# Kernel tuning notes

Hardware: AMD Instinct MI355X
Metric: run time of the kernel (lower is better)

The kernel has to match this reference:

```python
import functools
import jax, jax.numpy as jnp
from jax import lax

D_MODEL = 1024
BATCH = 8
SEQ = 2048
DEPTH = 1
DEC_BATCH = 128
DEC_SEQ = 4
PAST_LEN = 8192
PAGE_SIZE = 128

RET_HEADS = 4
RET_DK = 128
RET_DV = 256
RET_CHUNK = 128
MLA_HEADS = 8
MLA_Q_LORA = 384
MLA_KV_LORA = 256
MLA_D_NOPE = 128
MLA_D_ROPE = 64
MLA_D_V = 128
MLA_Q_BLOCK = 128
N_MEM = 256
X_HEADS = 4
X_HD = 64
N_BRANCH = 3
D_FF = -(-8 * D_MODEL // (3 * 256)) * 256
ROPE_BASE = 10000.0
RMS_EPS = 1e-6
IN_SIZES = (RET_HEADS * RET_DK, RET_HEADS * RET_DK, RET_HEADS * RET_DV, RET_HEADS * RET_DV,
            MLA_Q_LORA, MLA_KV_LORA, MLA_D_ROPE, X_HEADS * X_HD, N_BRANCH * D_MODEL)
D_IN = (2 * RET_HEADS * RET_DK + 2 * RET_HEADS * RET_DV + MLA_Q_LORA + MLA_KV_LORA
        + MLA_D_ROPE + X_HEADS * X_HD + N_BRANCH * D_MODEL)


def rms_norm(x, g):
    xf = x.astype(jnp.float32)
    y = xf * lax.rsqrt(jnp.mean(xf * xf, axis=-1, keepdims=True) + RMS_EPS)
    return (y * g.astype(jnp.float32)).astype(x.dtype)


def rope(x, pos):
    half = x.shape[-1] // 2
    inv = ROPE_BASE ** (-jnp.arange(half, dtype=jnp.float32) / half)
    ang = pos.astype(jnp.float32)[:, None] * inv[None, :]
    cos, sin = jnp.cos(ang)[:, None, :], jnp.sin(ang)[:, None, :]
    xf = x.astype(jnp.float32)
    x1, x2 = xf[..., :half], xf[..., half:]
    return jnp.concatenate([x1 * cos - x2 * sin, x1 * sin + x2 * cos], axis=-1).astype(x.dtype)


def split_cols(z):
    out, off = [], 0
    for n in IN_SIZES:
        out.append(z[..., off:off + n])
        off += n
    return out


def ret_log_gamma():
    return jnp.log1p(-jnp.exp2(-5.0 - jnp.arange(RET_HEADS, dtype=jnp.float32)))


def retention_chunk(q, k, v, s):
    L = q.shape[2]
    lg = ret_log_gamma()
    i = jnp.arange(L, dtype=jnp.float32)
    diff = i[:, None] - i[None, :]
    decay = jnp.where(diff[None] >= 0, jnp.exp(jnp.maximum(diff, 0.0)[None] * lg[:, None, None]), 0.0)
    q_dec = jnp.exp((i[None, :] + 1.0) * lg[:, None])
    k_dec = jnp.exp((L - 1.0 - i[None, :]) * lg[:, None])
    inner = jnp.einsum('bhid,bhjd->bhij', q, k) * decay
    o = (jnp.einsum('bhij,bhje->bhie', inner, v)
         + jnp.einsum('bhid,bhde->bhie', q * q_dec[None, :, :, None], s))
    s_new = (s * jnp.exp(L * lg)[None, :, None, None]
             + jnp.einsum('bhjd,bhje->bhde', k * k_dec[None, :, :, None], v))
    return o, s_new


def retention_prompt(q, k, v):
    b, S = q.shape[:2]
    nc = S // RET_CHUNK

    def to_chunks(t):
        return t.reshape(b, nc, RET_CHUNK, RET_HEADS, t.shape[-1]).transpose(1, 0, 3, 2, 4)

    def step(s, xs):
        qc, kc, vc = xs
        o, s = retention_chunk(qc, kc, vc, s)
        return s, o

    s0 = jnp.zeros((b, RET_HEADS, RET_DK, RET_DV), jnp.float32)
    s_fin, o = lax.scan(step, s0, (to_chunks(q), to_chunks(k), to_chunks(v)))
    o = o.transpose(1, 0, 3, 2, 4).reshape(b, S, RET_HEADS, RET_DV)
    return o, s_fin


def retention_sample(q, k, v, s0):
    tr = lambda t: t.transpose(0, 2, 1, 3)
    o, s = retention_chunk(tr(q), tr(k), tr(v), s0)
    return tr(o), s


def mla_prompt_attend(q_lat, q_pe, ckv, kpe):
    b, S = q_lat.shape[:2]
    nb = S // MLA_Q_BLOCK
    scale = (MLA_D_NOPE + MLA_D_ROPE) ** -0.5
    kpos = jnp.arange(S)

    def blk(xs):
        ql, qp, start = xs
        s = jnp.einsum('bqhl,bkl->bhqk', ql, ckv) + jnp.einsum('bqhr,bkr->bhqk', qp, kpe)
        qpos = start + jnp.arange(MLA_Q_BLOCK)
        mask = kpos[None, :] <= qpos[:, None]
        s = jnp.where(mask, s.astype(jnp.float32) * scale, -jnp.inf)
        p = jax.nn.softmax(s, axis=-1).astype(ckv.dtype)
        return jnp.einsum('bhqk,bkl->bqhl', p, ckv)

    def to_blocks(t):
        return t.reshape(b, nb, MLA_Q_BLOCK, *t.shape[2:]).swapaxes(0, 1)

    o = lax.map(blk, (to_blocks(q_lat), to_blocks(q_pe), jnp.arange(nb) * MLA_Q_BLOCK))
    return o.swapaxes(0, 1).reshape(b, S, MLA_HEADS, MLA_KV_LORA)


def mla_sample_attend(q_lat, q_pe, ckv_new, kpe_new, ckv_past, kpe_past):
    T = q_lat.shape[1]
    P = ckv_past.shape[1]
    scale = (MLA_D_NOPE + MLA_D_ROPE) ** -0.5
    s_past = (jnp.einsum('bqhl,bkl->bhqk', q_lat, ckv_past)
              + jnp.einsum('bqhr,bkr->bhqk', q_pe, kpe_past)).astype(jnp.float32) * scale
    s_new = (jnp.einsum('bqhl,bkl->bhqk', q_lat, ckv_new)
             + jnp.einsum('bqhr,bkr->bhqk', q_pe, kpe_new)).astype(jnp.float32) * scale
    causal = jnp.arange(T)[None, :] <= jnp.arange(T)[:, None]
    s_new = jnp.where(causal, s_new, -jnp.inf)
    p = jax.nn.softmax(jnp.concatenate([s_past, s_new], axis=-1), axis=-1)
    p_past = p[..., :P].astype(ckv_past.dtype)
    p_new = p[..., P:].astype(ckv_new.dtype)
    return (jnp.einsum('bhqk,bkl->bqhl', p_past, ckv_past)
            + jnp.einsum('bhqk,bkl->bqhl', p_new, ckv_new))


def mem_kv(mem, p):
    b, m, _ = mem.shape
    mn = rms_norm(mem, p['norm_mem'])
    k = (mn @ p['w_mem_k']).reshape(b, m, X_HEADS, X_HD)
    v = (mn @ p['w_mem_v']).reshape(b, m, X_HEADS, X_HD)
    return k, v


def mem_attend(q, mk, mv):
    s = jnp.einsum('bshd,bmhd->bhsm', q, mk).astype(jnp.float32) * (X_HD ** -0.5)
    p = jax.nn.softmax(s, axis=-1).astype(mv.dtype)
    return jnp.einsum('bhsm,bmhd->bshd', p, mv)


def decoder_layer(x, pos, mem_k, mem_v, p, ret_fn, mla_fn):
    b, s, _ = x.shape
    u = rms_norm(x, p['norm_mix_pre'])
    rq, rk, rv, rg, cq, ckv, kpe, xq, gates = split_cols(u @ p['w_in'])

    rq = rope(rq.reshape(b, s, RET_HEADS, RET_DK), pos).astype(jnp.float32)
    rk = rope(rk.reshape(b, s, RET_HEADS, RET_DK), pos).astype(jnp.float32) * (RET_DK ** -0.5)
    rv = rv.reshape(b, s, RET_HEADS, RET_DV).astype(jnp.float32)
    o_ret, ret_state = ret_fn(rq, rk, rv)
    o_ret = o_ret * lax.rsqrt(jnp.mean(o_ret * o_ret, axis=-1, keepdims=True) + RMS_EPS)
    o_ret = (jax.nn.silu(rg.astype(jnp.float32)) * o_ret.reshape(b, s, RET_HEADS * RET_DV)).astype(x.dtype)
    a_ret = o_ret @ p['w_ret_o']

    cq = rms_norm(cq, p['norm_q_lat'])
    q = (cq @ p['w_uq']).reshape(b, s, MLA_HEADS, MLA_D_NOPE + MLA_D_ROPE)
    q_nope, q_pe = q[..., :MLA_D_NOPE], rope(q[..., MLA_D_NOPE:], pos)
    q_lat = jnp.einsum('bshd,hld->bshl', q_nope, p['w_uk'])
    ckv = rms_norm(ckv, p['norm_kv_lat'])
    kpe = rope(kpe[:, :, None, :], pos)[:, :, 0, :]
    o_lat = mla_fn(q_lat, q_pe, ckv, kpe)
    o_mla = jnp.einsum('bshl,hld->bshd', o_lat, p['w_uv']).reshape(b, s, MLA_HEADS * MLA_D_V)
    a_mla = o_mla @ p['w_mla_o']

    o_x = mem_attend(xq.reshape(b, s, X_HEADS, X_HD), mem_k, mem_v).reshape(b, s, X_HEADS * X_HD)
    a_x = o_x @ p['w_x_o']

    g = jax.nn.sigmoid(gates.astype(jnp.float32)).reshape(b, s, N_BRANCH, D_MODEL)
    mixed = (g[:, :, 0] * a_ret + g[:, :, 1] * a_mla + g[:, :, 2] * a_x).astype(x.dtype)
    h = x + rms_norm(mixed @ p['w_out'], p['norm_mix_post'])
    f = rms_norm(h, p['norm_ffn_pre'])
    f = (jax.nn.silu(f @ p['w_ffn_gate']) * (f @ p['w_ffn_up'])) @ p['w_ffn_down']
    y = h + rms_norm(f, p['norm_ffn_post'])
    return y, ret_state, ckv, kpe


def setup_inputs(seed: int = 0) -> dict:
    key = jax.random.key(seed)
    ks = jax.random.split(key, 32)
    n_pages = PAST_LEN // PAGE_SIZE
    n_used = DEC_BATCH * n_pages
    n_pool = n_used + max(1, n_used // 4)

    def nrm(i, shape, scale=1.0):
        return jax.random.normal(ks[i], shape, jnp.float32) * scale

    def gain(i, n):
        return 1.0 + nrm(i, (DEPTH, n), 0.05)

    page_table = jax.random.permutation(ks[5], n_pool)[:n_used].reshape(DEC_BATCH, n_pages).astype(jnp.int32)
    return {
        'x_prompt': nrm(0, (BATCH, SEQ, D_MODEL)),
        'x_sample': nrm(1, (DEC_BATCH, DEC_SEQ, D_MODEL)),
        'mem_prompt': nrm(2, (BATCH, N_MEM, D_MODEL)),
        'cache_ckv': nrm(3, (DEPTH, n_pool, PAGE_SIZE, MLA_KV_LORA)),
        'cache_kpe': nrm(4, (DEPTH, n_pool, PAGE_SIZE, MLA_D_ROPE)),
        'page_table': page_table,
        'state_ret': nrm(6, (DEPTH, DEC_BATCH, RET_HEADS, RET_DK, RET_DV), 0.5),
        'cache_mem_k': nrm(7, (DEPTH, DEC_BATCH, N_MEM, X_HEADS, X_HD)),
        'cache_mem_v': nrm(8, (DEPTH, DEC_BATCH, N_MEM, X_HEADS, X_HD)),
        'norm_mix_pre': gain(9, D_MODEL),
        'norm_mix_post': gain(10, D_MODEL),
        'norm_ffn_pre': gain(11, D_MODEL),
        'norm_ffn_post': gain(12, D_MODEL),
        'norm_mem': gain(13, D_MODEL),
        'norm_q_lat': gain(14, MLA_Q_LORA),
        'norm_kv_lat': gain(15, MLA_KV_LORA),
        'w_in': nrm(16, (DEPTH, D_MODEL, D_IN), D_MODEL ** -0.5),
        'w_uq': nrm(17, (DEPTH, MLA_Q_LORA, MLA_HEADS * (MLA_D_NOPE + MLA_D_ROPE)), MLA_Q_LORA ** -0.5),
        'w_uk': nrm(18, (DEPTH, MLA_HEADS, MLA_KV_LORA, MLA_D_NOPE), MLA_KV_LORA ** -0.5),
        'w_uv': nrm(19, (DEPTH, MLA_HEADS, MLA_KV_LORA, MLA_D_V), MLA_KV_LORA ** -0.5),
        'w_mem_k': nrm(20, (DEPTH, D_MODEL, X_HEADS * X_HD), D_MODEL ** -0.5),
        'w_mem_v': nrm(21, (DEPTH, D_MODEL, X_HEADS * X_HD), D_MODEL ** -0.5),
        'w_ret_o': nrm(22, (DEPTH, RET_HEADS * RET_DV, D_MODEL), (RET_HEADS * RET_DV) ** -0.5),
        'w_mla_o': nrm(23, (DEPTH, MLA_HEADS * MLA_D_V, D_MODEL), (MLA_HEADS * MLA_D_V) ** -0.5),
        'w_x_o': nrm(24, (DEPTH, X_HEADS * X_HD, D_MODEL), (X_HEADS * X_HD) ** -0.5),
        'w_out': nrm(25, (DEPTH, D_MODEL, D_MODEL), D_MODEL ** -0.5),
        'w_ffn_gate': nrm(26, (DEPTH, D_MODEL, D_FF), D_MODEL ** -0.5),
        'w_ffn_up': nrm(27, (DEPTH, D_MODEL, D_FF), D_MODEL ** -0.5),
        'w_ffn_down': nrm(28, (DEPTH, D_FF, D_MODEL), D_FF ** -0.5),
    }


def reference(x_prompt, x_sample, mem_prompt, cache_ckv, cache_kpe, page_table, state_ret,
              cache_mem_k, cache_mem_v, norm_mix_pre, norm_mix_post, norm_ffn_pre, norm_ffn_post,
              norm_mem, norm_q_lat, norm_kv_lat, w_in, w_uq, w_uk, w_uv, w_mem_k, w_mem_v,
              w_ret_o, w_mla_o, w_x_o, w_out, w_ffn_gate, w_ffn_up, w_ffn_down):
    db = x_sample.shape[0]
    past_len = page_table.shape[1] * cache_ckv.shape[2]
    pos_p = jnp.arange(x_prompt.shape[1])
    pos_s = past_len + jnp.arange(x_sample.shape[1])

    y_prompt, y_sample = x_prompt, x_sample
# ... rest of the reference not shown
```

## Files before the change

kernel.hip:

```cpp
#include <hip/hip_runtime.h>
#include <cstdio>
#include <cstdint>

#ifndef PROBE_DUP
#define PROBE_DUP -1
#endif
#ifndef PROBE_SUB
#define PROBE_SUB 0xff
#endif
#ifndef MK_ONE_LAUNCH
#define MK_ONE_LAUNCH 1
#endif

#define LAS __attribute__((address_space(3)))
#define GAS __attribute__((address_space(1)))
#define DI __device__ __forceinline__
typedef float f32x4 __attribute__((ext_vector_type(4)));
typedef __bf16 bf16x2_t __attribute__((ext_vector_type(2)));
typedef float f32x2_t __attribute__((ext_vector_type(2)));
DI unsigned cvtpk(float lo, float hi) { f32x2_t v = {lo, hi}; bf16x2_t b = __builtin_convertvector(v, bf16x2_t); return __builtin_bit_cast(unsigned, b); }

namespace {
constexpr int DM = 1024, NB = 8, SEQ = 2048, NP = NB * SEQ, DB = 128, DS = 4, NS = DB * DS, NT = NP + NS;
constexpr int PAST = 8192, PAGE = 128, NPAGES = PAST / PAGE;
// ... 1027 lines not shown
struct QMla { const float* ql; const float* qp; DI float operator()(int d) const { return d < KVL ? ql[d] : qp[d - KVL]; } };
DI void rms_row(const float* x, const float* g, float* o, int n, int lane) {
    float s = 0.f;
    for (int i = lane; i < n; i += 64) { const float v = x[i]; s += v * v; }
    const float r = rsqrtf(wave_sum(s) / (float)n + EPS);
    for (int i = lane; i < n; i += 64) o[i] = x[i] * r * g[i];
}

DI void rms_row_bf16(const float* x, const float* g, bf16_t* o, int n, int lane) {
    float s = 0.f;
    for (int i = lane; i < n; i += 64) { const float v = x[i]; s += v * v; }
    const float r = rsqrtf(wave_sum(s) / (float)n + EPS);
    for (int i = lane; i < n; i += 64) o[i] = f2bf(x[i] * r * g[i]);
}
#define GEMM_PHASE(EPI, ...) pg8::gemm_phase<EPI, pg8::StaticOrder, true, true>(__VA_ARGS__)
#define GEMM_SPLIT(...) pg8::gemm_phase<pg8::EpiPart, pg8::SplitOrder, true, true>(__VA_ARGS__)
__global__ void __launch_bounds__(NTHREADS, 2) fwd_kernel(Args args) {
    extern __shared__ __attribute__((aligned(16))) unsigned char lds_raw[];
    LAS unsigned char* ldsb = (LAS unsigned char*)lds_raw;
    LAS float* lds = (LAS float*)ldsb;
    volatile LAS unsigned* MISC = (volatile LAS unsigned*)(ldsb + MISC_OFF);
    const int tid = threadIdx.x, lane = tid & 63, wave = tid >> 6;
    const int G = gridDim.x, bid = blockIdx.x;
    const int gw = bid * NWAVES + wave, NGW = G * NWAVES;
    unsigned char* ws = args.ws;
    float* out = args.out;
    const int lo = args.ph_lo, hi = args.ph_hi;

    if (tid < 64) MISC[tid] = 0u;
    __syncthreads();
    XcdBarrier bar; bar.bar = (unsigned*)(ws + WS_CTL) + CW_BAR; bar.x = 0; bar.st = MISC;
    if (hi - lo > 1) bar = xcd_barrier_post((unsigned*)(ws + WS_CTL) + CW_BAR, MISC);
#define IN(k) (lo <= (k) && (k) < hi)
#define SEAM(k) do { if (IN(k) && IN((k) + 1)) xcd_barrier(bar); } while (0)

#define x_prompt ((const float*)(args.in[0]))
#define x_sample ((const float*)(args.in[1]))
#define mem_prompt ((const float*)(args.in[2]))
#define cache_ckv ((const float*)(args.in[3]))
#define cache_kpe ((const float*)(args.in[4]))
#define page_table ((const int*)args.in[5])
#define state_ret ((const float*)(args.in[6]))
#define cache_mem_k ((const float*)(args.in[7]))
#define cache_mem_v ((const float*)(args.in[8]))
#define g_mix_pre ((const float*)(args.in[9]))
#define g_mix_post ((const float*)(args.in[10]))
#define g_ffn_pre ((const float*)(args.in[11]))
#define g_ffn_post ((const float*)(args.in[12]))
#define g_mem ((const float*)(args.in[13]))
#define g_qlat ((const float*)(args.in[14]))
#define g_kvlat ((const float*)(args.in[15]))
#define w_in ((const float*)(args.in[16]))
#define w_uq ((const float*)(args.in[17]))
#define w_uk ((const float*)(args.in[18]))
#define w_uv ((const float*)(args.in[19]))
#define w_mem_k ((const float*)(args.in[20]))
#define w_mem_v ((const float*)(args.in[21]))
#define w_ret_o ((const float*)(args.in[22]))
#define w_mla_o ((const float*)(args.in[23]))
#define w_x_o ((const float*)(args.in[24]))
#define w_out ((const float*)(args.in[25]))
#define w_gate ((const float*)(args.in[26]))
#define w_up ((const float*)(args.in[27]))
#define w_down ((const float*)(args.in[28]))
#define COSA ((float*)(ws + WS_COSA))
#define SINA ((float*)(ws + WS_SINA))
// ... 40 lines not shown
#define CQNb ((bf16_t*)(ws + WS_CQNB))
#define ORETNb ((bf16_t*)(ws + WS_ORETNB))
#define OMLAb ((bf16_t*)(ws + WS_OMLAB))
#define OXb ((bf16_t*)(ws + WS_OXB))
#define MIXb ((bf16_t*)(ws + WS_MIXB))
#define Fb ((bf16_t*)(ws + WS_FB))
#define ACTb ((bf16_t*)(ws + WS_ACTB))
#define WukT ((bf16_t*)(ws + WS_WUK_T))
#define WuvT ((bf16_t*)(ws + WS_WUV_T))
#define CKVNb ((bf16_t*)(ws + WS_CKVNB))
#define KPERb ((bf16_t*)(ws + WS_KPERB))
#define XQb ((bf16_t*)(ws + WS_XQB))
#define MKb ((bf16_t*)(ws + WS_MKB))
#define MVT ((bf16_t*)(ws + WS_MVT))
#define KN ((bf16_t*)(ws + WS_KN))
#define VT ((bf16_t*)(ws + WS_VT))
#define Qb ((bf16_t*)(ws + WS_QB))
#define RQt ((bf16_t*)(ws + WS_RQT))
#define RKt ((bf16_t*)(ws + WS_RKT))
#define RKtT ((bf16_t*)(ws + WS_RKTT))
#define RVT ((bf16_t*)(ws + WS_RVT))
#define UT ((float*)(ws + WS_UT))
#define SPT ((bf16_t*)(ws + WS_SPT))
#define QPEb ((bf16_t*)(ws + WS_QPEB))
#define WukB ((bf16_t*)(ws + WS_WUKB))
#define PART ((float*)(ws + WS_PART))
#define SGb ((bf16_t*)(ws + WS_SGB))
#define SRGb ((bf16_t*)(ws + WS_SRGB))
#define T0b ((bf16_t*)(ws + WS_T0B))
#define T1b ((bf16_t*)(ws + WS_T1B))
#define QLATb ((bf16_t*)(ws + WS_QLATB))
#define PO ((float*)(ws + WS_PO))
#define PML ((float*)(ws + WS_PML))
    if (IN(0)) {
        for (int i = bid * NTHREADS + tid; i < NPOS * 64 + NPOS * 32; i += G * NTHREADS) {
            const bool a = i < NPOS * 64; const int j = a ? i : i - NPOS * 64; const int half = a ? 64 : 32;
            const int p = j / half, f = j % half; const int pos = p < SEQ ? p : PAST + (p - SEQ);
            const float inv = powf(10000.0f, -(float)f / (float)half);
            const float ang = (float)pos * inv;
            double rev = (double)ang * 0.15915494309189535; rev -= floor(rev);
            const float r = (float)rev;
            const float sn = __builtin_amdgcn_sinf(r), cs = __builtin_amdgcn_cosf(r);
            if (a) { COSA[j] = cs; SINA[j] = sn; } else { COSB[j] = cs; SINB[j] = sn; }
        }
#pragma unroll 1
        for (int pass = 0; pass < 2; ++pass) {
            const int nrows = pass ? NB * NMEM : NT; const float* gsrc = pass ? g_mem : g_mix_pre; bf16_t* dst = pass ? MNb : Ub;
            f32x4 a[4];
#define P0_SRC(r_) (pass ? mem_prompt + (size_t)(r_) * DM : (r_) < NP ? x_prompt + (size_t)(r_) * DM : x_sample + (size_t)((r_) - NP) * DM)
#define P0_LOAD(r_, A_) do { const float* s_ = P0_SRC(r_); _Pragma("unroll") for (int j_ = 0; j_ < 4; ++j_) A_[j_] = *(const f32x4*)(s_ + 4 * lane + 256 * j_); } while (0)
            int row = gw;
            if (row < nrows) P0_LOAD(row, a);
#pragma unroll 1
            for (; row < nrows; row += NGW) {
                f32x4 an[4]; const int nr = row + NGW;
                if (nr < nrows) P0_LOAD(nr, an);
                float ss = 0.f;
#pragma unroll
                for (int j = 0; j < 4; ++j) ss += a[j][0] * a[j][0] + a[j][1] * a[j][1] + a[j][2] * a[j][2] + a[j][3] * a[j][3];
                const float r = rsqrtf(wave_sum(ss) * (1.f / DM) + EPS);
#pragma unroll
                for (int j = 0; j < 4; ++j) { const f32x4 v = a[j] * r * *(const f32x4*)(gsrc + 4 * lane + 256 * j); *(u32x2_t*)(dst + (size_t)row * DM + 4 * lane + 256 * j) = (u32x2_t){cvtpk(v[0], v[1]), cvtpk(v[2], v[3])}; }
#pragma unroll
                for (int j = 0; j < 4; ++j) a[j] = an[j];
            }
#undef P0_LOAD
#undef P0_SRC
        }
        {
            LAS float* scr = lds + wave * (64 * 33);
            int rot = 0;
            transpose_w(w_in, 1024, DIN, WinT, 1024, 0, scr, gw, NGW, lane, rot);
            for (int i = bid * NTHREADS + tid; i < (ZLD - DIN) * 1024 / 2; i += G * NTHREADS) ((unsigned*)(WinT + (size_t)DIN * 1024))[i] = 0u;
            for (int i = bid * NTHREADS + tid; i < MH * KVL * DNOPE / 4; i += G * NTHREADS) { const f32x4 v = *(const f32x4*)(w_uk + 4 * (size_t)i); *(u32x2_t*)(WukB + 4 * (size_t)i) = (u32x2_t){cvtpk(v[0], v[1]), cvtpk(v[2], v[3])}; }
            transpose_w(w_mem_k, 1024, 256, WmkvT, 1024, 0, scr, gw, NGW, lane, rot);
            transpose_w(w_mem_v, 1024, 256, WmkvT, 1024, 256, scr, gw, NGW, lane, rot);
            transpose_w(w_uq, QL, 1536, WuqT, QL, 0, scr, gw, NGW, lane, rot);
            transpose_w(w_ret_o, 1024, 1024, WcatT, CATLD, 0, scr, gw, NGW, lane, rot);
            transpose_w(w_mla_o, 1024, 1024, WcatT + 1024, CATLD, 0, scr, gw, NGW, lane, rot);
            transpose_w(w_x_o, 256, 1024, WcatT + 2048, CATLD, 0, scr, gw, NGW, lane, rot);
            transpose_w(w_out, 1024, 1024, WoT, 1024, 0, scr, gw, NGW, lane, rot);
            transpose_w(w_gate, 1024, DFF, WguT, 1024, 0, scr, gw, NGW, lane, rot, 2);
            transpose_w(w_up, 1024, DFF, WguT, 1024, 1, scr, gw, NGW, lane, rot, 2);
            transpose_w(w_down, DFF, 1024, WdT, DFF, 0, scr, gw, NGW, lane, rot);
            for (int hh = 0; hh < MH; ++hh) { transpose_w(w_uk + (size_t)hh * KVL * DNOPE, KVL, DNOPE, WukT, KVL, hh * DNOPE, scr, gw, NGW, lane, rot);
                                              transpose_w(w_uv + (size_t)hh * KVL * DVH, KVL, DVH, WuvT, KVL, hh * DVH, scr, gw, NGW, lane, rot); }
        }
    }
    SEAM(0);
    if (IN(1)) {
        static_assert(WS_MNB == WS_UB + (size_t)NT * 1024 * 2 && WS_WMKV_T == WS_WIN_T + (size_t)ZLD * 1024 * 2, "P1 stacks Ub|MNb and WinT|WmkvT");
        { pg8::Gemm g{Ub, WinT, NT + NB * NMEM, ZLD + 512, 1024, 1024, 1024}; pg8::P1Order S; S.init(G, bid); pg8::EpiP1 E{Zb, ZLD, out + O_MKP, out + O_MVP, SRGb, SGb, C_RG, C_G};
          pg8::gemm_phase<pg8::EpiP1, pg8::P1Order, true, true>(ldsb, g, S, E); }
        __syncthreads();
        { pg8::Gemm g{WinT + (size_t)C_RV * 1024, Ub, 1024, NP, 1024, 1024, 1024}; pg8::StaticOrder S; S.init(1024, NP, G, bid); pg8::EpiBf16S E{RVT, NT};
          GEMM_PHASE(pg8::EpiBf16S, ldsb, g, S, E); }
    }
    SEAM(1);
    if (IN(2)) {
        constexpr int KTP = 520;
        LAS bf16_t* Kt = (LAS bf16_t*)ldsb;
        const int ntile = NP / 64, nwork = ntile + (NS + 63) / 64;
        for (int wk = bid; wk < nwork; wk += G) {
            const bool prompt = wk < ntile; const int row_base = prompt ? wk * 64 : NP + (wk - ntile) * 64;
            __syncthreads();
            {
                const int hq = lane >> 4, f4 = (lane & 15) * 4;
                u32x2_t q1, q2, k1, k2, cv, p1, p2; u32x4_t cq8; f32x4 ca, sa, cb, sb; int p;
#define P2_LOAD(r_, Q1_, Q2_, K1_, K2_, CQ_, CV_, P1_, P2_, CA_, SA_, CB_, SB_, P_) do { const bf16_t* z_ = Zb + (size_t)(row_base + (r_)) * ZLD; P_ = pos_index(row_base + (r_)); \
                Q1_ = *(const u32x2_t*)(z_ + C_RQ + hq * RDK + f4); Q2_ = *(const u32x2_t*)(z_ + C_RQ + hq * RDK + 64 + f4); K1_ = *(const u32x2_t*)(z_ + C_RK + hq * RDK + f4); K2_ = *(const u32x2_t*)(z_ + C_RK + hq * RDK + 64 + f4); \
                CQ_ = (u32x4_t){0u, 0u, 0u, 0u}; if (lane < 48) CQ_ = *(const u32x4_t*)(z_ + C_CQ + 8 * lane); CV_ = *(const u32x2_t*)(z_ + C_CKV + 4 * lane); \
                P1_ = (u32x2_t){0u, 0u}; P2_ = P1_; CB_ = (f32x4){0.f, 0.f, 0.f, 0.f}; SB_ = CB_; \
                if (lane < 8) { P1_ = *(const u32x2_t*)(z_ + C_KPE + 4 * lane); P2_ = *(const u32x2_t*)(z_ + C_KPE + 32 + 4 * lane); CB_ = *(const f32x4*)(COSB + P_ * 32 + 4 * lane); SB_ = *(const f32x4*)(SINB + P_ * 32 + 4 * lane); } \
                CA_ = *(const f32x4*)(COSA + P_ * 64 + f4); SA_ = *(const f32x4*)(SINA + P_ * 64 + f4); } while (0)
#define BLO(x_) __builtin_bit_cast(float, (x_) << 16)
#define BHI(x_) __builtin_bit_cast(float, (x_) & 0xffff0000u)
                int r = wave;
                P2_LOAD(r, q1, q2, k1, k2, cq8, cv, p1, p2, ca, sa, cb, sb, p);
                for (; r < 64; r += NWAVES) {
                    u32x2_t q1n, q2n, k1n, k2n, cvn, p1n, p2n; u32x4_t cq8n; f32x4 can, san, cbn, sbn; int pn;
                    if (r + NWAVES < 64) P2_LOAD(r + NWAVES, q1n, q2n, k1n, k2n, cq8n, cvn, p1n, p2n, can, san, cbn, sbn, pn);
                    const int row = row_base + r; const int il = p & 127;
                    {
                        const float x1q[4] = {BLO(q1.x), BHI(q1.x), BLO(q1.y), BHI(q1.y)}, x2q[4] = {BLO(q2.x), BHI(q2.x), BLO(q2.y), BHI(q2.y)};
                        const float x1k[4] = {BLO(k1.x), BHI(k1.x), BLO(k1.y), BHI(k1.y)}, x2k[4] = {BLO(k2.x), BHI(k2.x), BLO(k2.y), BHI(k2.y)};
                        const float sc = 0.08838834764831845f;
                        float oq1[4], oq2[4], ok1[4], ok2[4];
#pragma unroll
                        for (int e = 0; e < 4; ++e) { oq1[e] = x1q[e] * ca[e] - x2q[e] * sa[e]; oq2[e] = x1q[e] * sa[e] + x2q[e] * ca[e];
                            ok1[e] = (x1k[e] * ca[e] - x2k[e] * sa[e]) * sc; ok2[e] = (x1k[e] * sa[e] + x2k[e] * ca[e]) * sc; }
                        if (prompt) {
                            const float fq = __expf((float)(il - 127) * lg_gamma(hq)), fk = 1.f / fq;
// ... 20 lines not shown
                    {
                        const float v_[4] = {BLO(cv.x), BHI(cv.x), BLO(cv.y), BHI(cv.y)};
                        const float rr = rsqrtf(wave_sum(v_[0] * v_[0] + v_[1] * v_[1] + v_[2] * v_[2] + v_[3] * v_[3]) * (1.f / KVL) + EPS);
                        const f32x4 g0 = *(const f32x4*)(g_kvlat + 4 * lane); const f32x4 o_ = {v_[0] * rr * g0[0], v_[1] * rr * g0[1], v_[2] * rr * g0[2], v_[3] * rr * g0[3]};
                        float* ockv = row < NP ? out + O_CKVP + (size_t)row * KVL : out + O_CKVS + (size_t)(row - NP) * KVL;
                        *(f32x4*)(ockv + 4 * lane) = o_; *(f32x4*)(CKVN + (size_t)row * KVL + 4 * lane) = o_;
                        *(u32x2_t*)(CKVNb + (size_t)row * KVL + 4 * lane) = (u32x2_t){cvtpk(o_[0], o_[1]), cvtpk(o_[2], o_[3])};
                    }
                    if (lane < 8) {
                        const float x1[4] = {BLO(p1.x), BHI(p1.x), BLO(p1.y), BHI(p1.y)}, x2[4] = {BLO(p2.x), BHI(p2.x), BLO(p2.y), BHI(p2.y)};
                        f32x4 o1, o2;
#pragma unroll
                        for (int e = 0; e < 4; ++e) { o1[e] = x1[e] * cb[e] - x2[e] * sb[e]; o2[e] = x1[e] * sb[e] + x2[e] * cb[e]; }
                        *(f32x4*)(KPER + (size_t)row * DROPE + 4 * lane) = o1; *(f32x4*)(KPER + (size_t)row * DROPE + 32 + 4 * lane) = o2;
                        float* okpe = row < NP ? out + O_KPEP + (size_t)row * DROPE : out + O_KPES + (size_t)(row - NP) * DROPE;
                        *(f32x4*)(okpe + 4 * lane) = o1; *(f32x4*)(okpe + 32 + 4 * lane) = o2;
                        *(u32x2_t*)(KPERb + (size_t)row * DROPE + 4 * lane) = (u32x2_t){cvtpk(o1[0], o1[1]), cvtpk(o1[2], o1[3])}; *(u32x2_t*)(KPERb + (size_t)row * DROPE + 32 + 4 * lane) = (u32x2_t){cvtpk(o2[0], o2[1]), cvtpk(o2[2], o2[3])};
                    }
                    q1 = q1n; q2 = q2n; k1 = k1n; k2 = k2n; cq8 = cq8n; cv = cvn; p1 = p1n; p2 = p2n; ca = can; sa = san; cb = cbn; sb = sbn; p = pn;
                }
#undef P2_LOAD
            }
            __syncthreads();
            if (prompt) {
#pragma unroll 2
                for (int i = 0; i < 8; ++i) { const int pc = tid + i * NTHREADS, f = pc >> 3, k8 = pc & 7;
                    const LAS bf16_t* c = Kt + (8 * k8) * KTP + f;
                    pg8::u32x4 o; o.x = (unsigned)c[0] | ((unsigned)c[KTP] << 16); o.y = (unsigned)c[2 * KTP] | ((unsigned)c[3 * KTP] << 16);
                    o.z = (unsigned)c[4 * KTP] | ((unsigned)c[5 * KTP] << 16); o.w = (unsigned)c[6 * KTP] | ((unsigned)c[7 * KTP] << 16);
                    *(pg8::u32x4*)(RKtT + (size_t)f * NP + row_base + 8 * k8) = o; }
            }
        }
    }
    if (IN(2)) {
        for (int i = bid * NTHREADS + tid; i < NB * NMEM * 256; i += G * NTHREADS) { MKb[i] = f2bf(out[O_MKP + i]);
            const int f = i / (NB * NMEM), r = i - f * (NB * NMEM); MVT[i] = f2bf(out[O_MVP + (size_t)r * 256 + f]); }
    }
    SEAM(2);
    if (IN(3)) { pg8::Gemm g{CQNb, WuqT, NT, 1536, QL, QL, QL}; pg8::StaticOrder S; S.init(NT, 1536, G, bid); pg8::EpiBf16S E{Qb, 1536};
        GEMM_PHASE(pg8::EpiBf16S, ldsb, g, S, E);
        __syncthreads();
        { pg8::Gemm g2{CKVNb, WukT, NP, 1024, KVL, KVL, KVL}; pg8::StaticOrder S2; S2.init(NP, 1024, G, bid); pg8::EpiBf16S E2{KN, 1024}; GEMM_PHASE(pg8::EpiBf16S, ldsb, g2, S2, E2); }
        __syncthreads();
        { pg8::Gemm g3{WuvT, CKVNb, 1024, NP, KVL, KVL, KVL}; pg8::StaticOrder S3; S3.init(1024, NP, G, bid); pg8::EpiBf16S E3{VT, NP}; GEMM_PHASE(pg8::EpiBf16S, ldsb, g3, S3, E3); }
        ret_state_phase(ldsb, RVT, RKtT, UT, bid, G); }
    SEAM(3);
    if (IN(4)) {
        for (int idx = bid * NTHREADS + tid; idx < NB * RH * 8192; idx += G * NTHREADS) {
            const int bh = idx >> 13, e = (idx & 8191) * 4; const float g128 = __expf(128.f * lg_gamma(bh & 3));
            f32x4 u[16];
#pragma unroll
            for (int c = 0; c < 16; ++c) u[c] = __builtin_nontemporal_load((const f32x4*)(UT + (size_t)(bh * 16 + c) * 32768 + e));
            f32x4 sp = {0.f, 0.f, 0.f, 0.f}, S = sp;
#pragma unroll
            for (int c = 0; c < 16; ++c) { *(u32x2_t*)(SPT + (size_t)(bh * 16 + c) * 32768 + e) = (u32x2_t){cvtpk(sp[0], sp[1]), cvtpk(sp[2], sp[3])}; S = sp + u[c]; sp = S * g128; }
            const int dv = e >> 7, dk = e & 127; float* o_ = out + O_RETP + (size_t)bh * 32768 + (size_t)dk * RDV + dv;
            o_[0] = S[0]; o_[RDV] = S[1]; o_[2 * RDV] = S[2]; o_[3 * RDV] = S[3];
        }
        {
            const int hd = lane >> 3, f4 = (lane & 7) * 4;
            u32x2_t x1, x2; f32x4 cb, sb;
#define P4_LOAD(r_, X1_, X2_, C_, S_) do { const bf16_t* q_ = Qb + (size_t)(r_) * 1536 + hd * DQH + DNOPE + f4; X1_ = *(const u32x2_t*)q_; X2_ = *(const u32x2_t*)(q_ + 32); \
            const int p_ = pos_index(r_); C_ = *(const f32x4*)(COSB + p_ * 32 + f4); S_ = *(const f32x4*)(SINB + p_ * 32 + f4); } while (0)
            int row = gw;
            if (row < NT) P4_LOAD(row, x1, x2, cb, sb);
            for (; row < NT; row += NGW) {
                u32x2_t x1n, x2n; f32x4 cbn, sbn; const int nr = row + NGW;
                if (nr < NT) P4_LOAD(nr, x1n, x2n, cbn, sbn);
                const float a0 = __builtin_bit_cast(float, x1.x << 16), a1 = __builtin_bit_cast(float, x1.x & 0xffff0000u), a2 = __builtin_bit_cast(float, x1.y << 16), a3 = __builtin_bit_cast(float, x1.y & 0xffff0000u);
                const float b0 = __builtin_bit_cast(float, x2.x << 16), b1 = __builtin_bit_cast(float, x2.x & 0xffff0000u), b2 = __builtin_bit_cast(float, x2.y << 16), b3 = __builtin_bit_cast(float, x2.y & 0xffff0000u);
                bf16_t* o_ = QPEb + (size_t)row * 512 + hd * DROPE + f4;
                *(u32x2_t*)o_ = (u32x2_t){cvtpk(a0 * cb[0] - b0 * sb[0], a1 * cb[1] - b1 * sb[1]), cvtpk(a2 * cb[2] - b2 * sb[2], a3 * cb[3] - b3 * sb[3])};
                *(u32x2_t*)(o_ + 32) = (u32x2_t){cvtpk(a0 * sb[0] + b0 * cb[0], a1 * sb[1] + b1 * cb[1]), cvtpk(a2 * sb[2] + b2 * cb[2], a3 * sb[3] + b3 * cb[3])};
                x1 = x1n; x2 = x2n; cb = cbn; sb = sbn;
            }
#undef P4_LOAD
        }
        for (int wt = gw; wt < MH * 16 * 2; wt += NGW) {
            const int lh = wt & 1, rb = (wt >> 1) & 15, head = wt >> 5; const int l31 = lane & 31, h8 = lane >> 5;
            f32x16 acc[4];
#pragma unroll
            for (int k_ = 0; k_ < 4; ++k_)
#pragma unroll
                for (int i = 0; i < 16; ++i) acc[k_][i] = 0.f;
            const bf16_t* ap = Qb + ((size_t)NP + 32 * rb + l31) * 1536 + head * DQH + 8 * h8;
            const bf16_t* bp = WukB + ((size_t)head * KVL + 128 * lh + l31) * DNOPE + 8 * h8;
#pragma unroll
            for (int s_ = 0; s_ < 8; ++s_) { const bf16x8 a = *(const bf16x8*)(ap + 16 * s_);
#pragma unroll
                for (int k_ = 0; k_ < 4; ++k_) { const bf16x8 b_ = *(const bf16x8*)(bp + (size_t)(32 * k_) * DNOPE + 16 * s_); acc[k_] = MFMA32(a, b_, acc[k_]); } }
#pragma unroll
            for (int k_ = 0; k_ < 4; ++k_)
#pragma unroll
                for (int i = 0; i < 16; ++i) QLATb[(size_t)(32 * rb + crow(i, h8)) * 2048 + head * KVL + 128 * lh + 32 * k_ + l31] = f2bf(acc[k_][i]);
        }
    }
    SEAM(4);
    if (IN(5)) {
        auto compute_units = [&]() __attribute__((always_inline)) {
        if (args.sub & 2) for (int it = bid; it < NB * MH * 4; it += G) {
            const int pr = __builtin_amdgcn_readfirstlane(it & 3), hh = __builtin_amdgcn_readfirstlane((it >> 2) & 7), b = __builtin_amdgcn_readfirstlane(it >> 5);
#pragma unroll 1
            for (int half = 0; half < 2; ++half) { const int qb = __builtin_amdgcn_readfirstlane(half ? pr : 7 - pr); const size_t row0 = (size_t)b * SEQ + qb * 256;
                SrcMlaP src{KN, KPERb, VT, Qb, QPEb, b, hh, row0};
                flash_unit<192, 128, true>(ldsb, src, qb * 256, 4 * (qb + 1), CATb + row0 * CATLD + 1024 + hh * DVH, CATLD, 0.07216878364870322f * 1.4426950408889634f); }
        }
        if (args.sub & 4) ret_out_phase(ldsb, RQt, RKt, RVT, SPT, ORET, bid, G);
        if (args.sub & 16) for (int it = bid; it < NB * XH * 8; it += G) {
            const int qb = __builtin_amdgcn_readfirstlane(it & 7), hh = __builtin_amdgcn_readfirstlane((it >> 3) & 3), b = __builtin_amdgcn_readfirstlane(it >> 5); const size_t row0 = (size_t)b * SEQ + qb * 256;
            SrcMemP src{MKb, MVT, Zb + C_XQ, b, hh, row0};
            flash_unit<64, 64, false>(ldsb, src, 0, 4, CATb + row0 * CATLD + 2048 + hh * XHD, CATLD, 0.125f * 1.4426950408889634f);
        }
        };
        const bool compute_first = ((bid >> 3) & 1) != 0;
        if (compute_first) compute_units();
        if (args.sub & 1) for (int it = bid; it < DB * MS_NSPLIT; it += G) { const int split = __builtin_amdgcn_readfirstlane(it % MS_NSPLIT), b = __builtin_amdgcn_readfirstlane(it / MS_NSPLIT);
            mla_sample_unit(ldsb, cache_ckv, cache_kpe, page_table, QLATb, QPEb, PO, PML, b, split, 0.07216878364870322f * 1.4426950408889634f); }
        if (args.sub & 8) for (int it = bid; it < DB * RH; it += G) {
            const int h = it & 3, b = it >> 2; const float lg = lg_gamma(h);
            const float* s0 = state_ret + (size_t)it * RDK * RDV;
            float* so = out + O_RETS + (size_t)it * RDK * RDV;
            LAS float* inner = lds;
            LAS float* qk = lds + 16;
            LAS float* vls = lds + 1040;
            LAS float* red = lds + 2064;
            f32x4 sv[16], vv[4];
#pragma unroll
            for (int r = 0; r < 16; ++r) sv[r] = __builtin_nontemporal_load((const f32x4*)(s0 + (size_t)(wave + 8 * r) * RDV + 4 * lane));
#pragma unroll
            for (int j = 0; j < DS; ++j) { const u32x2_t t_ = *(const u32x2_t*)(Zb + ((size_t)NP + b * DS + j) * ZLD + C_RV + h * RDV + 4 * lane); vv[j] = (f32x4){BLO(t_.x), BHI(t_.x), BLO(t_.y), BHI(t_.y)}; }
            __syncthreads();
// ... 45 lines not shown
#pragma unroll
                for (int q = 0; q < 4; ++q) { float a = kv[0] * qr[q][0] + kv[1] * qr[q][1] + kv[2] * qr[q][2] + kv[3] * qr[q][3];
                    a += __shfl_xor(a, 1); a += __shfl_xor(a, 2); a += __shfl_xor(a, 4); a += __shfl_xor(a, 8); pq[q] = a; }
                if ((lane & 15) == 0) {
#pragma unroll
                    for (int q = 0; q < 4; ++q) sc[(q * 4 + (lane >> 4)) * 256 + key] = pq[q] * (0.125f * 1.4426950408889634f); } }
            __syncthreads();
            for (int rr = wave * 2; rr < wave * 2 + 2; ++rr) {
                f32x4 v = *(LAS f32x4*)(sc + rr * 256 + 4 * lane);
                const float mx = wave_max(fmaxf(fmaxf(v[0], v[1]), fmaxf(v[2], v[3])));
#pragma unroll
                for (int e = 0; e < 4; ++e) v[e] = __builtin_amdgcn_exp2f(v[e] - mx);
                const float inv = 1.f / wave_sum(v[0] + v[1] + v[2] + v[3]);
                *(LAS f32x4*)(sc + rr * 256 + 4 * lane) = v * inv; }
            __syncthreads();
            f32x4 acc[4];
#pragma unroll
            for (int q = 0; q < 4; ++q) acc[q] = (f32x4){0.f, 0.f, 0.f, 0.f};
#pragma unroll 8
            for (int kk = 0; kk < 32; ++kk) { const int key = 32 * wave + kk; const f32x4 vv = __builtin_nontemporal_load((const f32x4*)(vb_ + (size_t)key * 256 + 4 * lane));
#pragma unroll
                for (int q = 0; q < 4; ++q) acc[q] += sc[(q * 4 + (lane >> 4)) * 256 + key] * vv; }
#pragma unroll
            for (int q = 0; q < 4; ++q) *(LAS f32x4*)(red + (wave * 4 + q) * 256 + 4 * lane) = acc[q];
            __syncthreads();
            { const int q = tid >> 7, e2 = (tid & 127) * 2; float o0 = 0.f, o1 = 0.f;
#pragma unroll
              for (int w_ = 0; w_ < NWAVES; ++w_) { o0 += red[(w_ * 4 + q) * 256 + e2]; o1 += red[(w_ * 4 + q) * 256 + e2 + 1]; }
              *(unsigned*)(CATb + ((size_t)NP + b * DS + q) * CATLD + 2048 + e2) = cvtpk(o0, o1); }
        }
            if (!compute_first) compute_units();
    }
    SEAM(5);
    if (IN(6)) {
        for (int bt = bid; bt < NS; bt += G) {
            const int b = bt >> 2;
            const int head = wave; const float c2 = 0.07216878364870322f * 1.4426950408889634f;
            LAS float* ol = lds + wave * KVL;
            { const int t = bt & 3;
                const int qi = t * 8 + head; const size_t qrow = (size_t)b * DS + t;
                float qv[5];
#pragma unroll
                for (int c = 0; c < 5; ++c) { const int d = lane + 64 * c; const bf16_t raw = d < KVL ? QLATb[qrow * 2048 + head * KVL + d] : QPEb[(NP + qrow) * 512 + head * DROPE + (d - KVL)];
                    qv[c] = __builtin_bit_cast(float, (unsigned)raw << 16); }
                float sc[DS]; float M = -INFINITY;
#pragma unroll
                for (int j = 0; j < DS; ++j) { const size_t krow = (size_t)NP + b * DS + j; float a = 0.f;
#pragma unroll
                    for (int c = 0; c < 5; ++c) { const int d = lane + 64 * c; a += qv[c] * (d < KVL ? CKVN[krow * KVL + d] : KPER[krow * DROPE + (d - KVL)]); }
                    a = wave_sum(a) * c2; sc[j] = (j <= t) ? a : -INFINITY; M = fmaxf(M, sc[j]); }
                float ms[MS_NSPLIT], ls[MS_NSPLIT];
#pragma unroll
                for (int sp = 0; sp < MS_NSPLIT; ++sp) { const int item = b * MS_NSPLIT + sp; ms[sp] = PML[(item * 32 + qi) * 2]; ls[sp] = PML[(item * 32 + qi) * 2 + 1]; M = fmaxf(M, ms[sp]); }
                float L = 0.f; float acc[4] = {0.f, 0.f, 0.f, 0.f};
#pragma unroll
                for (int sp = 0; sp < MS_NSPLIT; ++sp) { const int item = b * MS_NSPLIT + sp; const float wgt = __builtin_amdgcn_exp2f(ms[sp] - M); L += ls[sp] * wgt;
#pragma unroll
                    for (int c = 0; c < 4; ++c) acc[c] += wgt * PO[((size_t)item * 32 + qi) * KVL + lane + 64 * c]; }
#pragma unroll
                for (int j = 0; j < DS; ++j) { const float wgt = __builtin_amdgcn_exp2f(sc[j] - M); L += wgt; const size_t krow = (size_t)NP + b * DS + j;
#pragma unroll
                    for (int c = 0; c < 4; ++c) acc[c] += wgt * CKVN[krow * KVL + lane + 64 * c]; }
                const float inv = 1.f / L;
#pragma unroll
                for (int c = 0; c < 4; ++c) ol[lane + 64 * c] = acc[c] * inv;
                __syncthreads();
                float a0 = 0.f, a1 = 0.f; const float* wv = w_uv + (size_t)head * KVL * DVH;
#pragma unroll 8
                for (int l = 0; l < KVL; ++l) { const float x = ol[l]; a0 += x * wv[(size_t)l * DVH + lane]; a1 += x * wv[(size_t)l * DVH + 64 + lane]; }
                CATb[((size_t)NP + qrow) * CATLD + 1024 + head * DVH + lane] = f2bf(a0); CATb[((size_t)NP + qrow) * CATLD + 1024 + head * DVH + 64 + lane] = f2bf(a1);
                __syncthreads();
            }
        }
        {
            f32x4 a[4]; u32x2_t gz[4];
#define P6_LOAD(r_, A_, B_) do { _Pragma("unroll") for (int j_ = 0; j_ < 4; ++j_) { A_[j_] = *(const f32x4*)(ORET + (size_t)(r_) * 1024 + 4 * lane + 256 * j_); \
                                                                              B_[j_] = *(const u32x2_t*)(SRGb + (size_t)(r_) * 1024 + 4 * lane + 256 * j_); } } while (0)
            int row = gw;
            if (row < NT) P6_LOAD(row, a, gz);
            for (; row < NT; row += NGW) {
                f32x4 an[4]; u32x2_t gn[4]; const int nr = row + NGW;
                if (nr < NT) P6_LOAD(nr, an, gn);
#pragma unroll
                for (int j = 0; j < 4; ++j) {
                    const float ss = wave_sum(a[j][0] * a[j][0] + a[j][1] * a[j][1] + a[j][2] * a[j][2] + a[j][3] * a[j][3]);
                    const float r = rsqrtf(ss * (1.f / RDV) + EPS);
                    float o_[4];
#pragma unroll
                    for (int e = 0; e < 4; ++e) { const unsigned gw_ = e < 2 ? gz[j].x : gz[j].y; o_[e] = __builtin_bit_cast(float, (e & 1) ? (gw_ & 0xffff0000u) : (gw_ << 16)) * a[j][e] * r; }
                    *(u32x2_t*)(CATb + (size_t)row * CATLD + 4 * lane + 256 * j) = (u32x2_t){cvtpk(o_[0], o_[1]), cvtpk(o_[2], o_[3])};
                }
#pragma unroll
                for (int j = 0; j < 4; ++j) { a[j] = an[j]; gz[j] = gn[j]; }
            }
#undef P6_LOAD
        }
    }
    SEAM(6);
    if (IN(7)) {
        { pg8::StaticOrder S; S.init(NP, 1024, G, bid); pg8::Gemm g{CATb, WcatT, NP, 1024, CATLD, CATLD, CATLD}; pg8::EpiGate3 E{SGb, MIXb, 1024, 16, 32};
          pg8::gemm_phase<pg8::EpiGate3, pg8::StaticOrder, true, true>(ldsb, g, S, E); }
        __syncthreads();
        { pg8::Gemm g{CATb, WcatT, NT, 1024, 256, CATLD, CATLD, 256}; pg8::SplitOrder SS{9, bid}; pg8::EpiPart E{PART}; GEMM_SPLIT(ldsb, g, SS, E); }
    }
    SEAM(7);
    if (IN(8)) {
        for (int i = bid * NTHREADS + tid; i < NS * 256; i += G * NTHREADS) { const int r = i >> 8, c4 = (i & 255) * 4; const size_t o_ = (size_t)r * 1024 + c4;
            f32x4 mix = {0.f, 0.f, 0.f, 0.f};
#pragma unroll
            for (int br = 0; br < 3; ++br) { f32x4 a = *(const f32x4*)(PART + (size_t)(br == 2 ? 8 : 4 * br) * (512 * 1024) + o_);
                if (br < 2) {
#pragma unroll
                    for (int k_ = 1; k_ < 4; ++k_) a += *(const f32x4*)(PART + (size_t)(4 * br + k_) * (512 * 1024) + o_); }
                const u32x2_t gq = *(const u32x2_t*)(SGb + (size_t)(NP + r) * 3072 + br * 1024 + c4);
                mix[0] += a[0] * __builtin_bit_cast(float, gq.x << 16); mix[1] += a[1] * __builtin_bit_cast(float, gq.x & 0xffff0000u);
                mix[2] += a[2] * __builtin_bit_cast(float, gq.y << 16); mix[3] += a[3] * __builtin_bit_cast(float, gq.y & 0xffff0000u); }
            *(u32x2_t*)(MIXb + (size_t)(NP + r) * 1024 + c4) = (u32x2_t){cvtpk(mix[0], mix[1]), cvtpk(mix[2], mix[3])}; }
    }
    SEAM(8);
    if (IN(9)) { pg8::Gemm g{MIXb, WoT, NP, 1024, 1024, 1024, 1024}; pg8::StaticOrder S; S.init(NP, 1024, G, bid); pg8::EpiBf16S E{HPb, 1024};
        GEMM_PHASE(pg8::EpiBf16S, ldsb, g, S, E);
        __syncthreads();
        { pg8::Gemm g2{MIXb, WoT, NT, 1024, 256, 1024, 1024, 256}; pg8::SplitOrder SS{4, bid}; pg8::EpiPart E2{PART}; GEMM_SPLIT(ldsb, g2, SS, E2); } }
    SEAM(9);
    if (IN(10)) {
        f32x4 gp[4], gf[4], a[4], b[4];
#pragma unroll
        for (int j = 0; j < 4; ++j) { gp[j] = *(const f32x4*)(g_mix_post + 4 * lane + 256 * j); gf[j] = *(const f32x4*)(g_ffn_pre + 4 * lane + 256 * j); }
#define P10_LOAD(r_, A_, B_) do { const float* xr_ = (r_) < NP ? x_prompt + (size_t)(r_) * DM : x_sample + (size_t)((r_) - NP) * DM; \
        _Pragma("unroll") for (int j_ = 0; j_ < 4; ++j_) { B_[j_] = *(const f32x4*)(xr_ + 4 * lane + 256 * j_); \
            if ((r_) < NP) { const u32x2_t h_ = *(const u32x2_t*)(HPb + (size_t)(r_) * DM + 4 * lane + 256 * j_); A_[j_] = bf4_to_f32(h_.x, h_.y); } \
            else { const float* p_ = PART + (size_t)((r_) - NP) * DM + 4 * lane + 256 * j_; A_[j_] = (*(const f32x4*)p_ + *(const f32x4*)(p_ + 512 * 1024)) + (*(const f32x4*)(p_ + 2 * 512 * 1024) + *(const f32x4*)(p_ + 3 * 512 * 1024)); } } } while (0)
        int row = gw;
        if (row < NT) P10_LOAD(row, a, b);
        for (; row < NT; row += NGW) {
            f32x4 an[4], bn[4]; const int nr = row + NGW;
            if (nr < NT) P10_LOAD(nr, an, bn);
            float ss = 0.f;
#pragma unroll
            for (int j = 0; j < 4; ++j) ss += a[j][0] * a[j][0] + a[j][1] * a[j][1] + a[j][2] * a[j][2] + a[j][3] * a[j][3];
            float r = rsqrtf(wave_sum(ss) * (1.f / DM) + EPS); ss = 0.f;
#pragma unroll
            for (int j = 0; j < 4; ++j) { a[j] = b[j] + a[j] * r * gp[j]; *(u32x2_t*)(Hb + (size_t)row * DM + 4 * lane + 256 * j) = (u32x2_t){cvtpk(a[j][0], a[j][1]), cvtpk(a[j][2], a[j][3])};
                ss += a[j][0] * a[j][0] + a[j][1] * a[j][1] + a[j][2] * a[j][2] + a[j][3] * a[j][3]; }
            r = rsqrtf(wave_sum(ss) * (1.f / DM) + EPS);
#pragma unroll
            for (int j = 0; j < 4; ++j) { const f32x4 f_ = a[j] * r * gf[j]; *(u32x2_t*)(Fb + (size_t)row * DM + 4 * lane + 256 * j) = (u32x2_t){cvtpk(f_[0], f_[1]), cvtpk(f_[2], f_[3])}; }
#pragma unroll
            for (int j = 0; j < 4; ++j) { a[j] = an[j]; b[j] = bn[j]; }
        }
#undef P10_LOAD
    }
    SEAM(10);
    if (IN(11)) {
        pg8::Gemm g{Fb, WguT, NT, 2 * DFF, 1024, 1024, 1024}; pg8::StaticOrder S; S.init(NT, 2 * DFF, G, bid); pg8::EpiSwiGLU E{ACTb, DFF};
        GEMM_PHASE(pg8::EpiSwiGLU, ldsb, g, S, E);
    }
    SEAM(11);
    if (IN(13)) { pg8::Gemm g{ACTb, WdT, NP, 1024, DFF, DFF, DFF}; pg8::StaticOrder S; S.init(NP, 1024, G, bid); pg8::EpiBf16S E{FOb, 1024};
        GEMM_PHASE(pg8::EpiBf16S, ldsb, g, S, E);
        __syncthreads();
        { pg8::Gemm g2{ACTb, WdT, NT, 1024, 256, DFF, DFF, 256}; pg8::SplitOrder SS{11, bid}; pg8::EpiPart E2{PART}; GEMM_SPLIT(ldsb, g2, SS, E2); } }
    SEAM(13);
    if (IN(14)) {
        f32x4 gp[4], a[4], b[4];
#pragma unroll
        for (int j = 0; j < 4; ++j) gp[j] = *(const f32x4*)(g_ffn_post + 4 * lane + 256 * j);
#define P14_LOAD(r_, A_, B_) do { _Pragma("unroll") for (int j_ = 0; j_ < 4; ++j_) { { const u32x2_t h_ = *(const u32x2_t*)(Hb + (size_t)(r_) * DM + 4 * lane + 256 * j_); B_[j_] = bf4_to_f32(h_.x, h_.y); } \
            if ((r_) < NP) { const u32x2_t f_ = *(const u32x2_t*)(FOb + (size_t)(r_) * DM + 4 * lane + 256 * j_); A_[j_] = bf4_to_f32(f_.x, f_.y); } \
            else { const float* p_ = PART + (size_t)((r_) - NP) * DM + 4 * lane + 256 * j_; f32x4 a_ = *(const f32x4*)p_; \
                _Pragma("unroll") for (int k_ = 1; k_ < 11; ++k_) a_ += *(const f32x4*)(p_ + (size_t)k_ * 512 * 1024); A_[j_] = a_; } } } while (0)
        int row = gw;
        if (row < NT) P14_LOAD(row, a, b);
        for (; row < NT; row += NGW) {
            f32x4 an[4], bn[4]; const int nr = row + NGW;
            if (nr < NT) P14_LOAD(nr, an, bn);
            float ss = 0.f;
#pragma unroll
            for (int j = 0; j < 4; ++j) ss += a[j][0] * a[j][0] + a[j][1] * a[j][1] + a[j][2] * a[j][2] + a[j][3] * a[j][3];
            const float r = rsqrtf(wave_sum(ss) * (1.f / DM) + EPS);
            float* y = row < NP ? out + O_YP + (size_t)row * DM : out + O_YS + (size_t)(row - NP) * DM;
#pragma unroll
            for (int j = 0; j < 4; ++j) *(f32x4*)(y + 4 * lane + 256 * j) = b[j] + a[j] * r * gp[j];
#pragma unroll
            for (int j = 0; j < 4; ++j) { a[j] = an[j]; b[j] = bn[j]; }
        }
#undef P14_LOAD
    }
#undef IN
#undef SEAM
}
#undef x_prompt
#undef x_sample
#undef mem_prompt
#undef cache_ckv
#undef cache_kpe
#undef page_table
#undef state_ret
#undef cache_mem_k
#undef cache_mem_v
#undef g_mix_pre
#undef g_mix_post
#undef g_ffn_pre
#undef g_ffn_post
#undef g_mem
#undef g_qlat
#undef g_kvlat
#undef w_in
#undef w_uq
#undef w_uk
#undef w_uv
#undef w_mem_k
#undef w_mem_v
#undef w_ret_o
#undef w_mla_o
#undef w_x_o
#undef w_out
#undef w_gate
#undef w_up
#undef w_down
#undef COSA
#undef SINA
#undef COSB
// ... 103 lines not shown
```

Measured before the change: 1.509 ms.

## Batch sample MLA value up-projection across 32 rows with MFMA

Phase 6 now gives each block 32 sample rows of one head, with 8 waves handling batches and 4 time steps each. The normalized latent keys are kept in registers and reused for both the score and the value accumulation. The attention outputs are staged as bf16 in LDS, and the w_uv projection runs as a 32-row MFMA against the pre-transposed bf16 WuvT. This replaces the per-row scalar fp32 loop that re-read w_uv for every query row. A PHASE_IDS macro also recomputes thread ids per phase behind an asm barrier, which is meant to cut register pressure from long-lived values.

```diff
diff --git a/kernel.hip b/kernel.hip
--- a/kernel.hip
+++ b/kernel.hip
@@ -1083,6 +1083,7 @@
     XcdBarrier bar; bar.bar = (unsigned*)(ws + WS_CTL) + CW_BAR; bar.x = 0; bar.st = MISC;
     if (hi - lo > 1) bar = xcd_barrier_post((unsigned*)(ws + WS_CTL) + CW_BAR, MISC);
 #define IN(k) (lo <= (k) && (k) < hi)
+#define PHASE_IDS int tid_l_ = threadIdx.x; asm volatile("" : "+v"(tid_l_)); const int tid = tid_l_, lane = tid & 63, wave = tid >> 6, gw = bid * NWAVES + wave; (void)tid; (void)lane; (void)wave; (void)gw;
 #define SEAM(k) do { if (IN(k) && IN((k) + 1)) xcd_barrier(bar); } while (0)
 
 #define x_prompt ((const float*)(args.in[0]))
@@ -1189,7 +1190,7 @@
 #define QLATb ((bf16_t*)(ws + WS_QLATB))
 #define PO ((float*)(ws + WS_PO))
 #define PML ((float*)(ws + WS_PML))
-    if (IN(0)) {
+    if (IN(0)) { PHASE_IDS
         for (int i = bid * NTHREADS + tid; i < NPOS * 64 + NPOS * 32; i += G * NTHREADS) {
             const bool a = i < NPOS * 64; const int j = a ? i : i - NPOS * 64; const int half = a ? 64 : 32;
             const int p = j / half, f = j % half; const int pos = p < SEQ ? p : PAST + (p - SEQ);
@@ -1254,7 +1255,7 @@
           GEMM_PHASE(pg8::EpiBf16S, ldsb, g, S, E); }
     }
     SEAM(1);
-    if (IN(2)) {
+    if (IN(2)) { PHASE_IDS
         constexpr int KTP = 520;
         LAS bf16_t* Kt = (LAS bf16_t*)ldsb;
         const int ntile = NP / 64, nwork = ntile + (NS + 63) / 64;
@@ -1341,7 +1342,7 @@
             }
         }
     }
-    if (IN(2)) {
+    if (IN(2)) { PHASE_IDS
         for (int i = bid * NTHREADS + tid; i < NB * NMEM * 256; i += G * NTHREADS) { MKb[i] = f2bf(out[O_MKP + i]);
             const int f = i / (NB * NMEM), r = i - f * (NB * NMEM); MVT[i] = f2bf(out[O_MVP + (size_t)r * 256 + f]); }
     }
@@ -1354,7 +1355,7 @@
         { pg8::Gemm g3{WuvT, CKVNb, 1024, NP, KVL, KVL, KVL}; pg8::StaticOrder S3; S3.init(1024, NP, G, bid); pg8::EpiBf16S E3{VT, NP}; GEMM_PHASE(pg8::EpiBf16S, ldsb, g3, S3, E3); }
         ret_state_phase(ldsb, RVT, RKtT, UT, bid, G); }
     SEAM(3);
-    if (IN(4)) {
+    if (IN(4)) { PHASE_IDS
         for (int idx = bid * NTHREADS + tid; idx < NB * RH * 8192; idx += G * NTHREADS) {
             const int bh = idx >> 13, e = (idx & 8191) * 4; const float g128 = __expf(128.f * lg_gamma(bh & 3));
             f32x4 u[16];
@@ -1405,7 +1406,7 @@
         }
     }
     SEAM(4);
-    if (IN(5)) {
+    if (IN(5)) { PHASE_IDS
         auto compute_units = [&]() __attribute__((always_inline)) {
         if (args.sub & 2) for (int it = bid; it < NB * MH * 4; it += G) {
             const int pr = __builtin_amdgcn_readfirstlane(it & 3), hh = __builtin_amdgcn_readfirstlane((it >> 2) & 7), b = __builtin_amdgcn_readfirstlane(it >> 5);
@@ -1517,12 +1518,19 @@
             if (!compute_first) compute_units();
     }
     SEAM(5);
-    if (IN(6)) {
-        for (int bt = bid; bt < NS; bt += G) {
-            const int b = bt >> 2;
-            const int head = wave; const float c2 = 0.07216878364870322f * 1.4426950408889634f;
-            LAS float* ol = lds + wave * KVL;
-            { const int t = bt & 3;
+    if (IN(6)) { PHASE_IDS
+        for (int task = bid; task < (NS / 32) * MH; task += G) {
+            const int head = task & 7, rb = task >> 3, b = 8 * rb + wave; const float c2 = 0.07216878364870322f * 1.4426950408889634f;
+            constexpr int OLP = 264;
+            LAS bf16_t* ol = (LAS bf16_t*)ldsb;
+            __syncthreads();
+            float kn[DS][5];
+#pragma unroll
+            for (int j = 0; j < DS; ++j) { const size_t krow = (size_t)NP + b * DS + j;
+#pragma unroll
+                for (int c = 0; c < 5; ++c) { const int d = lane + 64 * c; kn[j][c] = d < KVL ? CKVN[krow * KVL + d] : KPER[krow * DROPE + (d - KVL)]; } }
+#pragma unroll
+            for (int t = 0; t < DS; ++t) {
                 const int qi = t * 8 + head; const size_t qrow = (size_t)b * DS + t;
                 float qv[5];
 #pragma unroll
@@ -1530,10 +1538,10 @@
                     qv[c] = __builtin_bit_cast(float, (unsigned)raw << 16); }
                 float sc[DS]; float M = -INFINITY;
 #pragma unroll
-                for (int j = 0; j < DS; ++j) { const size_t krow = (size_t)NP + b * DS + j; float a = 0.f;
-#pragma unroll
-                    for (int c = 0; c < 5; ++c) { const int d = lane + 64 * c; a += qv[c] * (d < KVL ? CKVN[krow * KVL + d] : KPER[krow * DROPE + (d - KVL)]); }
-                    a = wave_sum(a) * c2; sc[j] = (j <= t) ? a : -INFINITY; M = fmaxf(M, sc[j]); }
+                for (int j = 0; j < DS; ++j) { float a_ = 0.f;
+#pragma unroll
+                    for (int c = 0; c < 5; ++c) a_ += qv[c] * kn[j][c];
+                    a_ = wave_sum(a_) * c2; sc[j] = (j <= t) ? a_ : -INFINITY; M = fmaxf(M, sc[j]); }
                 float ms[MS_NSPLIT], ls[MS_NSPLIT];
 #pragma unroll
                 for (int sp = 0; sp < MS_NSPLIT; ++sp) { const int item = b * MS_NSPLIT + sp; ms[sp] = PML[(item * 32 + qi) * 2]; ls[sp] = PML[(item * 32 + qi) * 2 + 1]; M = fmaxf(M, ms[sp]); }
@@ -1543,18 +1551,24 @@
 #pragma unroll
                     for (int c = 0; c < 4; ++c) acc[c] += wgt * PO[((size_t)item * 32 + qi) * KVL + lane + 64 * c]; }
 #pragma unroll
-                for (int j = 0; j < DS; ++j) { const float wgt = __builtin_amdgcn_exp2f(sc[j] - M); L += wgt; const size_t krow = (size_t)NP + b * DS + j;
-#pragma unroll
-                    for (int c = 0; c < 4; ++c) acc[c] += wgt * CKVN[krow * KVL + lane + 64 * c]; }
+                for (int j = 0; j < DS; ++j) { const float wgt = __builtin_amdgcn_exp2f(sc[j] - M); L += wgt;
+#pragma unroll
+                    for (int c = 0; c < 4; ++c) acc[c] += wgt * kn[j][c]; }
                 const float inv = 1.f / L;
 #pragma unroll
-                for (int c = 0; c < 4; ++c) ol[lane + 64 * c] = acc[c] * inv;
-                __syncthreads();
-                float a0 = 0.f, a1 = 0.f; const float* wv = w_uv + (size_t)head * KVL * DVH;
-#pragma unroll 8
-                for (int l = 0; l < KVL; ++l) { const float x = ol[l]; a0 += x * wv[(size_t)l * DVH + lane]; a1 += x * wv[(size_t)l * DVH + 64 + lane]; }
-                CATb[((size_t)NP + qrow) * CATLD + 1024 + head * DVH + lane] = f2bf(a0); CATb[((size_t)NP + qrow) * CATLD + 1024 + head * DVH + 64 + lane] = f2bf(a1);
-                __syncthreads();
+                for (int c = 0; c < 4; ++c) ol[(4 * wave + t) * OLP + lane + 64 * c] = f2bf(acc[c] * inv);
+            }
+            __syncthreads();
+            if (wave < 4) {
+                const int l31 = lane & 31, h8 = lane >> 5;
+                f32x16 acc;
+#pragma unroll
+                for (int i = 0; i < 16; ++i) acc[i] = 0.f;
+                const bf16_t* bp = WuvT + (size_t)(head * DVH + 32 * wave + l31) * KVL + 8 * h8;
+#pragma unroll
+                for (int s_ = 0; s_ < 16; ++s_) { const bf16x8 a_ = *(const LAS bf16x8*)(ol + l31 * OLP + 16 * s_ + 8 * h8); const bf16x8 b_ = *(const bf16x8*)(bp + 16 * s_); acc = MFMA32(a_, b_, acc); }
+#pragma unroll
+                for (int i = 0; i < 16; ++i) CATb[((size_t)NP + 32 * rb + crow(i, h8)) * CATLD + 1024 + head * DVH + 32 * wave + l31] = f2bf(acc[i]);
             }
         }
         {
@@ -1589,7 +1603,7 @@
         { pg8::Gemm g{CATb, WcatT, NT, 1024, 256, CATLD, CATLD, 256}; pg8::SplitOrder SS{9, bid}; pg8::EpiPart E{PART}; GEMM_SPLIT(ldsb, g, SS, E); }
     }
     SEAM(7);
-    if (IN(8)) {
+    if (IN(8)) { PHASE_IDS
         for (int i = bid * NTHREADS + tid; i < NS * 256; i += G * NTHREADS) { const int r = i >> 8, c4 = (i & 255) * 4; const size_t o_ = (size_t)r * 1024 + c4;
             f32x4 mix = {0.f, 0.f, 0.f, 0.f};
 #pragma unroll
@@ -1608,7 +1622,7 @@
         __syncthreads();
         { pg8::Gemm g2{MIXb, WoT, NT, 1024, 256, 1024, 1024, 256}; pg8::SplitOrder SS{4, bid}; pg8::EpiPart E2{PART}; GEMM_SPLIT(ldsb, g2, SS, E2); } }
     SEAM(9);
-    if (IN(10)) {
+    if (IN(10)) { PHASE_IDS
         f32x4 gp[4], gf[4], a[4], b[4];
 #pragma unroll
         for (int j = 0; j < 4; ++j) { gp[j] = *(const f32x4*)(g_mix_post + 4 * lane + 256 * j); gf[j] = *(const f32x4*)(g_ffn_pre + 4 * lane + 256 * j); }
@@ -1647,7 +1661,7 @@
         __syncthreads();
         { pg8::Gemm g2{ACTb, WdT, NT, 1024, 256, DFF, DFF, 256}; pg8::SplitOrder SS{11, bid}; pg8::EpiPart E2{PART}; GEMM_SPLIT(ldsb, g2, SS, E2); } }
     SEAM(13);
-    if (IN(14)) {
+    if (IN(14)) { PHASE_IDS
         f32x4 gp[4], a[4], b[4];
 #pragma unroll
         for (int j = 0; j < 4; ++j) gp[j] = *(const f32x4*)(g_ffn_post + 4 * lane + 256 * j);
@@ -1674,6 +1688,7 @@
     }
 #undef IN
 #undef SEAM
+#undef PHASE_IDS
 }
 #undef x_prompt
 #undef x_sample
```

New measurement: 1.476 ms. 1.02x faster.
